# Kernel tuning notes

Hardware: AMD Instinct MI355X
Metric: run time of the kernel (lower is better)

## Reference

```python
import jax, jax.numpy as jnp
from jax import lax

D_MODEL = 1024
BATCH = 2
SEQ = 8192
DEPTH = 4

HEAD_DIM = 128
N_Q_HEADS = 8
N_KV_HEADS = 2
Q_PER_KV = N_Q_HEADS // N_KV_HEADS
ATTN_WIDTH = N_Q_HEADS * HEAD_DIM
KV_WIDTH = N_KV_HEADS * HEAD_DIM
WINDOW = 128
BLOCK = 128
ROPE_THETA = 10000.0

D_RNN = D_MODEL
N_RNN_BLOCKS = 8
RNN_BLOCK_W = D_RNN // N_RNN_BLOCKS
CONV_W = 4
LRU_C = 8.0

N_IN = ATTN_WIDTH + 2 * KV_WIDTH + 2 * D_RNN + 2 * D_MODEL
SPLITS = [ATTN_WIDTH,
          ATTN_WIDTH + KV_WIDTH,
          ATTN_WIDTH + 2 * KV_WIDTH,
          ATTN_WIDTH + 2 * KV_WIDTH + D_RNN,
          ATTN_WIDTH + 2 * KV_WIDTH + 2 * D_RNN,
          ATTN_WIDTH + 2 * KV_WIDTH + 2 * D_RNN + D_MODEL]

N_GROUPS = 4
EXPERTS_PER_GROUP = 8
N_EXPERTS = N_GROUPS * EXPERTS_PER_GROUP
TOP_K = 2
D_EXPERT = 512
MOE_BLOCK = 128

ALPHA = (2 * DEPTH) ** 0.25
BETA = (8 * DEPTH) ** -0.25
LN_EPS = 1e-5


def layer_norm(x, g, b):
    xf = x.astype(jnp.float32)
    mu = xf.mean(-1, keepdims=True)
    var = jnp.square(xf - mu).mean(-1, keepdims=True)
    y = (xf - mu) * lax.rsqrt(var + LN_EPS) * g.astype(jnp.float32) + b.astype(jnp.float32)
    return y.astype(x.dtype)


def rope(t):
    S = t.shape[1]
    inv = ROPE_THETA ** (-jnp.arange(0, HEAD_DIM, 2, dtype=jnp.float32) / HEAD_DIM)
    ang = jnp.arange(S, dtype=jnp.float32)[:, None] * inv[None, :]
    cos = jnp.cos(ang)[None, :, None, :]
    sin = jnp.sin(ang)[None, :, None, :]
    tf = t.astype(jnp.float32)
    t1, t2 = tf[..., : HEAD_DIM // 2], tf[..., HEAD_DIM // 2:]
    return jnp.concatenate([t1 * cos - t2 * sin, t2 * cos + t1 * sin], axis=-1).astype(t.dtype)


def window_attention(q, k, v, sink):
    B, S = q.shape[0], q.shape[1]
    nb = S // BLOCK
    qb = q.reshape(B, nb, BLOCK, N_KV_HEADS, Q_PER_KV, HEAD_DIM)

    def neighbours(t):
        tp = jnp.pad(t, ((0, 0), (BLOCK, BLOCK), (0, 0), (0, 0)))
        tp = tp.reshape(B, nb + 2, BLOCK, N_KV_HEADS, HEAD_DIM)
        return jnp.concatenate([tp[:, :-2], tp[:, 1:-1], tp[:, 2:]], axis=2)

    kw, vw = neighbours(k), neighbours(v)
    s = jnp.einsum('bnqhgd,bnkhd->bnhgqk', qb, kw,
                   preferred_element_type=jnp.float32) * (HEAD_DIM ** -0.5)
    qi = jnp.arange(BLOCK)[:, None]
    kj = jnp.arange(3 * BLOCK)[None, :]
    rel = kj - BLOCK - qi
    kpos = jnp.arange(nb)[:, None, None] * BLOCK + kj[None] - BLOCK
    mask = (jnp.abs(rel) <= WINDOW)[None] & (kpos >= 0) & (kpos < S)
    s = jnp.where(mask[None, :, None, None], s, -1e30)
    sk = sink.astype(jnp.float32).reshape(1, 1, N_KV_HEADS, Q_PER_KV, 1, 1)
    m = jnp.maximum(s.max(-1, keepdims=True), sk)
    p = jnp.exp(s - m)
    denom = p.sum(-1, keepdims=True) + jnp.exp(sk - m)
    p = (p / denom).astype(v.dtype)
    o = jnp.einsum('bnhgqk,bnkhd->bnqhgd', p, vw)
    return o.reshape(B, S, ATTN_WIDTH)


def centred_conv(x, w, b):
    S = x.shape[1]
    left = CONV_W // 2
    xp = jnp.pad(x, ((0, 0), (left, CONV_W - 1 - left), (0, 0)))
    y = xp[:, 0:S] * w[0]
    for tap in range(1, CONV_W):
        y = y + xp[:, tap:tap + S] * w[tap]
    return y + b


def block_diag(x, w, b):
    B, S = x.shape[0], x.shape[1]
    y = jnp.einsum('bsnc,ncd->bsnd', x.reshape(B, S, N_RNN_BLOCKS, RNN_BLOCK_W), w)
    return y.reshape(B, S, D_RNN) + b


def linear_scan(a, u):
    def comb(left, right):
        a1, b1 = left
        a2, b2 = right
        return a1 * a2, a2 * b1 + b2
    _, h = lax.associative_scan(comb, (a, u), axis=1)
    return h


def rg_lru(xc, w_r, b_r, w_i, b_i, lam, reverse):
    r = jax.nn.sigmoid(block_diag(xc, w_r, b_r).astype(jnp.float32))
    i = jax.nn.sigmoid(block_diag(xc, w_i, b_i).astype(jnp.float32))
    log_a = -LRU_C * r * jax.nn.softplus(-lam.astype(jnp.float32))
    a = jnp.exp(log_a)
    mult = jnp.sqrt(-jnp.expm1(2.0 * log_a))
    u = xc.astype(jnp.float32) * i * mult
    if reverse:
        h = jnp.flip(linear_scan(jnp.flip(a, 1), jnp.flip(u, 1)), 1)
    else:
        h = linear_scan(a, u)
    return h


def mixer(x, w_in, w_sink, w_conv, b_conv, w_rec_gate, b_rec_gate, w_in_gate, b_in_gate,
          lru_lambda, w_attn_o, w_rnn_o, w_out):
    B, S = x.shape[0], x.shape[1]
    z = x @ w_in
    q, k, v, xr, yr, ga, gr = jnp.split(z, SPLITS, axis=-1)
    q = rope(q.reshape(B, S, N_Q_HEADS, HEAD_DIM))
    k = rope(k.reshape(B, S, N_KV_HEADS, HEAD_DIM))
    v = v.reshape(B, S, N_KV_HEADS, HEAD_DIM)
    y_attn = window_attention(q, k, v, w_sink) @ w_attn_o

    xc = centred_conv(xr, w_conv, b_conv)
    h = (rg_lru(xc, w_rec_gate[0], b_rec_gate[0], w_in_gate[0], b_in_gate[0], lru_lambda[0], False)
         + rg_lru(xc, w_rec_gate[1], b_rec_gate[1], w_in_gate[1], b_in_gate[1], lru_lambda[1], True))
    y_rnn = (h.astype(x.dtype) * jax.nn.gelu(yr, approximate=True)) @ w_rnn_o

    merged = jax.nn.sigmoid(ga) * y_attn + jax.nn.sigmoid(gr) * y_rnn
    return merged @ w_out


def hier_moe(x, w_rg, b_rg, w_re, b_re, w_g, w_u, w_d):
    B, S, D = x.shape
    T = B * S
    xt = x.reshape(T, D)
    g_prob = jax.nn.softmax((xt @ w_rg + b_rg).astype(jnp.float32), axis=-1)
    g_val, g_idx = lax.top_k(g_prob, 1)
    e_logits = (xt @ w_re + b_re).astype(jnp.float32).reshape(T, N_GROUPS, EXPERTS_PER_GROUP)
    e_in_group = jnp.take_along_axis(e_logits, g_idx[:, :, None], axis=1)[:, 0]
    top_l, top_i = lax.top_k(e_in_group, TOP_K)
    gate = jax.nn.softmax(top_l, axis=-1) * g_val

    eid = (g_idx * EXPERTS_PER_GROUP + top_i).reshape(-1)
    tok = jnp.repeat(jnp.arange(T, dtype=jnp.int32), TOP_K)
    wt = gate.reshape(-1).astype(x.dtype)
    n_assign = T * TOP_K
    order = jnp.argsort(eid)
    se = eid[order]
    counts = jnp.bincount(eid, length=N_EXPERTS)
    starts = jnp.cumsum(counts) - counts
    pcounts = (counts + MOE_BLOCK - 1) // MOE_BLOCK * MOE_BLOCK
    pends = jnp.cumsum(pcounts)
    pstarts = pends - pcounts
    dest = pstarts[se] + jnp.arange(n_assign, dtype=jnp.int32) - starts[se]
    n_blocks = -(-n_assign // MOE_BLOCK) + N_EXPERTS
    n_rows = n_blocks * MOE_BLOCK
    buf_tok = jnp.full((n_rows,), T, jnp.int32).at[dest].set(tok[order])
    buf_w = jnp.zeros((n_rows,), x.dtype).at[dest].set(wt[order])
    block_e = jnp.minimum(jnp.searchsorted(pends, jnp.arange(n_blocks) * MOE_BLOCK, side='right'),
                          N_EXPERTS - 1)
    x_pad = jnp.concatenate([xt, jnp.zeros((1, D), xt.dtype)], axis=0)
    xb = x_pad[buf_tok].reshape(n_blocks, MOE_BLOCK, D)

    def expert_block(args):
        xblk, e = args
        hid = jax.nn.silu(xblk @ w_g[e]) * (xblk @ w_u[e])
        return hid @ w_d[e]

    yb = lax.map(expert_block, (xb, block_e)).reshape(n_rows, D) * buf_w[:, None]
    out = jnp.zeros((T + 1, D), x.dtype).at[buf_tok].add(yb)[:T]
    return out.reshape(B, S, D)


def setup_inputs(seed: int = 0) -> dict:
    key = jax.random.key(seed)
    ks = jax.random.split(key, 24)
    f32 = jnp.float32

    def nrm(k, shape, scale):
        return jax.random.normal(k, shape, f32) * scale

    x = nrm(ks[0], (BATCH, SEQ, D_MODEL), 1.0)
    col_scale = jnp.concatenate([jnp.ones((ATTN_WIDTH + KV_WIDTH,), f32),
                                 jnp.full((KV_WIDTH,), BETA, f32),
                                 jnp.ones((2 * D_RNN + 2 * D_MODEL,), f32)])
    w_in = nrm(ks[1], (DEPTH, D_MODEL, N_IN), D_MODEL ** -0.5) * col_scale
    w_sink = nrm(ks[2], (DEPTH, N_Q_HEADS), 0.5)
    w_conv = nrm(ks[3], (DEPTH, CONV_W, D_RNN), CONV_W ** -0.5)
    b_conv = nrm(ks[4], (DEPTH, D_RNN), 0.02)
    w_rec_gate = nrm(ks[5], (DEPTH, 2, N_RNN_BLOCKS, RNN_BLOCK_W, RNN_BLOCK_W), RNN_BLOCK_W ** -0.5)
    b_rec_gate = nrm(ks[6], (DEPTH, 2, D_RNN), 0.02)
    w_in_gate = nrm(ks[7], (DEPTH, 2, N_RNN_BLOCKS, RNN_BLOCK_W, RNN_BLOCK_W), RNN_BLOCK_W ** -0.5)
    b_in_gate = nrm(ks[8], (DEPTH, 2, D_RNN), 0.02)
    u = jax.random.uniform(ks[9], (DEPTH, 2, D_RNN), f32, 0.9, 0.999)
    s = u ** (1.0 / LRU_C)
    lru_lambda = jnp.log(s) - jnp.log1p(-s)
    w_attn_o = nrm(ks[10], (DEPTH, ATTN_WIDTH, D_MODEL), ATTN_WIDTH ** -0.5 * BETA)
    w_rnn_o = nrm(ks[11], (DEPTH, D_RNN, D_MODEL), D_RNN ** -0.5 * BETA)
    w_out = nrm(ks[12], (DEPTH, D_MODEL, D_MODEL), D_MODEL ** -0.5 * BETA)
    ln_g = 1.0 + nrm(ks[13], (DEPTH, 2, D_MODEL), 0.02)
    ln_b = nrm(ks[14], (DEPTH, 2, D_MODEL), 0.02)
    w_router_group = nrm(ks[15], (DEPTH, D_MODEL, N_GROUPS), D_MODEL ** -0.5)
    b_router_group = nrm(ks[16], (DEPTH, N_GROUPS), 0.01)
    w_router_expert = nrm(ks[17], (DEPTH, D_MODEL, N_EXPERTS), D_MODEL ** -0.5)
    b_router_expert = nrm(ks[18], (DEPTH, N_EXPERTS), 0.01)
    w_exp_gate = nrm(ks[19], (DEPTH, N_EXPERTS, D_MODEL, D_EXPERT), D_MODEL ** -0.5)
    w_exp_up = nrm(ks[20], (DEPTH, N_EXPERTS, D_MODEL, D_EXPERT), D_MODEL ** -0.5 * BETA)
    w_exp_down = nrm(ks[21], (DEPTH, N_EXPERTS, D_EXPERT, D_MODEL), D_EXPERT ** -0.5 * BETA)
    return {"x": x, "w_in": w_in, "w_sink": w_sink, "w_conv": w_conv, "b_conv": b_conv,
            "w_rec_gate": w_rec_gate, "b_rec_gate": b_rec_gate,
            "w_in_gate": w_in_gate, "b_in_gate": b_in_gate, "lru_lambda": lru_lambda,
            "w_attn_o": w_attn_o, "w_rnn_o": w_rnn_o, "w_out": w_out,
            "ln_g": ln_g, "ln_b": ln_b,
            "w_router_group": w_router_group, "b_router_group": b_router_group,
            "w_router_expert": w_router_expert, "b_router_expert": b_router_expert,
            "w_exp_gate": w_exp_gate, "w_exp_up": w_exp_up, "w_exp_down": w_exp_down}


def reference(x, w_in, w_sink, w_conv, b_conv, w_rec_gate, b_rec_gate, w_in_gate, b_in_gate,
              lru_lambda, w_attn_o, w_rnn_o, w_out, ln_g, ln_b,
              w_router_group, b_router_group, w_router_expert, b_router_expert,
              w_exp_gate, w_exp_up, w_exp_down):
    for l in range(DEPTH):
        mix = mixer(x, w_in[l], w_sink[l], w_conv[l], b_conv[l], w_rec_gate[l], b_rec_gate[l],
                    w_in_gate[l], b_in_gate[l], lru_lambda[l], w_attn_o[l], w_rnn_o[l], w_out[l])
        x = layer_norm(ALPHA * x + mix, ln_g[l, 0], ln_b[l, 0])
        ffn = hier_moe(x, w_router_group[l], b_router_group[l], w_router_expert[l], b_router_expert[l],
                       w_exp_gate[l], w_exp_up[l], w_exp_down[l])
        x = layer_norm(ALPHA * x + ffn, ln_g[l, 1], ln_b[l, 1])
    return x
```

## Files before the change

### kernel.hip

```cpp
#include <hip/hip_runtime.h>
#include <hip/hip_bf16.h>
#include <cstdio>
#include <cstdint>

#ifndef MK_ONE_LAUNCH
#define MK_ONE_LAUNCH 1
#endif
#ifndef EN_ATTN
#define EN_ATTN 1
#endif
#ifndef EN_RNN
#define EN_RNN 1
#endif
#ifndef EN_MOE
#define EN_MOE 1
#endif

constexpr int DM = 1024, NBATCH = 2, SEQ = 8192, TOK = NBATCH * SEQ, DEPTH = 4;
constexpr int HD = 128, NQH = 8, NKVH = 2, KVW = NKVH * HD, WIN = 128;
constexpr int NIN = 5632;
constexpr int NEXP = 32, DEXP = 512, MOE_ROWS_MAX = 40960, MOE_TILES_MAX = 160;
constexpr float ALPHA = 1.6817928305074292f;
constexpr float LN_EPS = 1e-5f;
constexpr int CHUNK = 128, NCHUNK = SEQ / CHUNK;
// ... 605 lines not shown

__device__ __forceinline__ void xcd_barrier(const XcdBarrier& b) {
    asm volatile("s_waitcnt vmcnt(0)" ::: "memory");
    __syncthreads();
    if (threadIdx.x == 0) {
        unsigned* bar = b.bar;
        __builtin_amdgcn_s_waitcnt(0);
        unsigned nloc = b.st[0], nx = b.st[1];
        if (nloc == 0u) { xcd_barrier_complete(bar, b.x, nloc, nx); b.st[0] = nloc; b.st[1] = nx; }
        const unsigned old = xb_add(&bar[XB_XSUB(b.x)], 1u);
        const unsigned gen = old / nloc;
        if (old + 1u == (gen + 1u) * nloc) {
            __builtin_amdgcn_fence(__ATOMIC_RELEASE, "agent");
            asm volatile("s_waitcnt vmcnt(0)" ::: "memory");
            const unsigned og = xb_add(&bar[XB_TOP], 1u);
            const unsigned tg = og / nx;
            if (og + 1u == (tg + 1u) * nx) xb_add(&bar[XB_TOPGEN], 1u);
            else XB_SPIN(xb_ld(&bar[XB_TOPGEN]) == tg, bar);
            __builtin_amdgcn_fence(__ATOMIC_ACQUIRE, "agent");
            xb_add(&bar[XB_XGEN(b.x)], 1u);
            asm volatile("s_waitcnt vmcnt(0)" ::: "memory");
        } else {
            XB_SPIN(xb_ld(&bar[XB_XGEN(b.x)]) == gen, bar);
            __builtin_amdgcn_fence(__ATOMIC_ACQUIRE, "agent");
            asm volatile("s_waitcnt vmcnt(0)" ::: "memory");
        }
    }
    __syncthreads();
}
template <int MAP> __device__ __forceinline__ int dest_row(int n, int aux) {
    if (MAP == 1) { if (n >= 1280) return n; const int hb = n & ~127, d = n & 127, dd = d & 63; return hb + 32 * (dd >> 4) + 8 * ((dd >> 2) & 3) + 4 * (d >> 6) + (dd & 3); }
    if (MAP == 2) return 256 * (n >> 7) + 128 * aux + (n & 127);
    return n;
}
template <int MAP> __device__ __forceinline__ void p0_transpose_item(const float* W, int K, int N, bf16raw* WT, int aux, LAS float* scr, int item, int lane, float scale = 1.f) {
    const int nblk = N / 32, kb = item / nblk, nb = item % nblk, k0 = 64 * kb, n0 = 32 * nb;
    float t[32];
#pragma unroll
    for (int i = 0; i < 32; ++i) { const int kk = 2 * i + (lane >> 5); t[i] = __builtin_nontemporal_load(W + (size_t)(k0 + kk) * N + n0 + (lane & 31)); }
#pragma unroll
    for (int i = 0; i < 32; ++i) { const int kk = 2 * i + (lane >> 5); scr[kk * 33 + (lane & 31)] = t[i] * scale; }
    LDS_WAIT(); asm volatile("" ::: "memory");
    const int c = lane & 7;
#pragma unroll
    for (int j = 0; j < 4; ++j) { const int n = (lane >> 3) + 8 * j; const LAS float* s = scr + (8 * c) * 33 + n;
        v4u o; o.x = pk2(s[0 * 33], s[1 * 33]); o.y = pk2(s[2 * 33], s[3 * 33]); o.z = pk2(s[4 * 33], s[5 * 33]); o.w = pk2(s[6 * 33], s[7 * 33]);
        *(v4u*)(WT + (size_t)dest_row<MAP>(n0 + n, aux) * K + k0 + 8 * c) = o; }
    LDS_WAIT(); asm volatile("" ::: "memory");
}
struct Ptrs {
    const float* in[22]; float* out; unsigned char* ws;
};
__device__ __forceinline__ void p0_prologue(const Ptrs& P, LAS unsigned char* lds, int vcu, int G, int wave, int lane) {
    LAS float* scr = (LAS float*)(lds + wave * 16384);
    const int gw = vcu * NWAVES + wave, NGW = G * NWAVES;
    bf16raw* WIN = (bf16raw*)(P.ws + WS_WIN); bf16raw* WAO = (bf16raw*)(P.ws + WS_WAO); bf16raw* WRO = (bf16raw*)(P.ws + WS_WRO); bf16raw* WOUT = (bf16raw*)(P.ws + WS_WOUT);
    bf16raw* WG = (bf16raw*)(P.ws + WS_WG); bf16raw* WGU = (bf16raw*)(P.ws + WS_WGU); bf16raw* WD = (bf16raw*)(P.ws + WS_WD);
    constexpr int I_IN = 16 * (NIN / 32);
    constexpr int I_SQ = 16 * 32;
    constexpr int I_G = 2 * 4;
    constexpr int I_E = 16 * 16;
    constexpr int N_IN = DEPTH * I_IN, N_SQ = DEPTH * I_SQ, N_G = DEPTH * 16 * I_G, N_E = DEPTH * NEXP * I_E;
    constexpr int NITEMS = N_IN + 3 * N_SQ + 2 * N_G + 3 * N_E;
    for (int it = gw; it < NITEMS; it += NGW) {
        int r = it;
        if (r < N_IN) { const int l = r / I_IN; p0_transpose_item<1>(P.in[1] + (size_t)l * DM * NIN, DM, NIN, WIN + (size_t)l * NIN * DM, 0, scr, r % I_IN, lane); continue; } r -= N_IN;
        if (r < N_SQ) { const int l = r / I_SQ; p0_transpose_item<0>(P.in[10] + (size_t)l * DM * DM, DM, DM, WAO + (size_t)l * DM * DM, 0, scr, r % I_SQ, lane); continue; } r -= N_SQ;
        if (r < N_SQ) { const int l = r / I_SQ; p0_transpose_item<0>(P.in[11] + (size_t)l * DM * DM, DM, DM, WRO + (size_t)l * DM * DM, 0, scr, r % I_SQ, lane); continue; } r -= N_SQ;
        if (r < N_SQ) { const int l = r / I_SQ; p0_transpose_item<0>(P.in[12] + (size_t)l * DM * DM, DM, DM, WOUT + (size_t)l * DM * DM, 0, scr, r % I_SQ, lane); continue; } r -= N_SQ;
        if (r < 2 * N_G) { const int gate = r / N_G; r -= gate * N_G; const int mat = r / I_G;
            const int l = mat >> 4, dir = (mat >> 3) & 1, n = mat & 7;
            p0_transpose_item<0>(P.in[gate ? 7 : 5] + (size_t)mat * 16384, 128, 128, WG + ((size_t)((l * 2 + dir) * 2 + gate) * 8 + n) * 16384, 0, scr, r % I_G, lane, -1.4426950408889634f); continue; }     r -= 2 * N_G;
        if (r < 2 * N_E) { const int s = r / N_E; r -= s * N_E; const int le = r / I_E;
            p0_transpose_item<2>(P.in[s ? 20 : 19] + (size_t)le * DM * DEXP, DM, DEXP, WGU + (size_t)le * 1024 * DM, s, scr, r % I_E, lane); continue; } r -= 2 * N_E;
        { const int le = r / I_E; p0_transpose_item<0>(P.in[21] + (size_t)le * DEXP * DM, DEXP, DM, WD + (size_t)le * DM * DEXP, 0, scr, r % I_E, lane); }
    }
    const int gt = gw * 64 + lane, NGT = NGW * 64;
    float* rc = (float*)(P.ws + WS_RCOS); float* rs = (float*)(P.ws + WS_RSIN);
    for (int i = gt; i < SEQ * 64; i += NGT) { const int t = i >> 6, f = i & 63;
        const float inv = (float)pow(10000.0, -(double)f / 64.0); const float ang = (float)t * inv;
        rc[i] = (float)cos((double)ang); rs[i] = (float)sin((double)ang); }
    float* sp = (float*)(P.ws + WS_SP);
    for (int i = gt; i < DEPTH * 2 * 1024; i += NGT) { const double lam = (double)P.in[9][i]; sp[i] = (float)(8.0 * log1p(exp(-lam))); }
    float* wr = (float*)(P.ws + WS_WR);
    for (int i = gt; i < DEPTH * 36 * 1024; i += NGT) { const int l = i / (36 * 1024), o = (i / 1024) % 36, k = i & 1023;
        wr[i] = o < 4 ? P.in[15][((size_t)l * 1024 + k) * 4 + o] : P.in[17][((size_t)l * 1024 + k) * 32 + (o - 4)]; }
    bf16raw* XB = (bf16raw*)(P.ws + WS_XB);
    for (int i = gt; i < TOK * DM / 8; i += NGT) { const f32x4 a = *(const f32x4*)(P.in[0] + (size_t)i * 8), b = *(const f32x4*)(P.in[0] + (size_t)i * 8 + 4);
        v4u o; o.x = pk2(a[0], a[1]); o.y = pk2(a[2], a[3]); o.z = pk2(b[0], b[1]); o.w = pk2(b[2], b[3]); *(v4u*)(XB + (size_t)i * 8) = o; }
}

constexpr int XC_LD = 272;
constexpr int SCAN_XC = 0, SCAN_OUT = 128 * XC_LD, OUT_LD = 528;
typedef float f32x4s __attribute__((ext_vector_type(4)));
__device__ __forceinline__ int xc_off(int row, int chunk) { return row * XC_LD + (((chunk + 4 * (row >> 4)) & 15) << 4); }
constexpr int SCAN_CW = SCAN_OUT + 128 * OUT_LD;
constexpr int LDS_CARRY = 131072 + 1024;
__device__ __forceinline__ void carry_prep(const Ptrs& P, LAS unsigned char* lds, int vcu, int G, int tid) {
    const f32x2* SUMM = (const f32x2*)(P.ws + WS_SUMM);
#pragma unroll 1
    for (int k2 = 0; k2 < 2; ++k2) {
        const int idx = tid + NTHREADS * k2, ui = idx >> 8, dir = (idx >> 7) & 1, chn = idx & 127;
        const int id = vcu + G * ui, b = id >> 9, ch = (id >> 3) & 63, n = id & 7, gc = n * 128 + chn;
        const int nlist = dir == 0 ? ch : (NCHUNK - 1 - ch);
        const f32x2* base = SUMM + ((size_t)((b * 2 + dir) * NCHUNK)) * 1024 + gc;
        float carry = 0.f;
#pragma unroll 1
        for (int i0 = 0; i0 < nlist; i0 += 16) {
            f32x2 s[16];
#pragma unroll
            for (int i = 0; i < 16; ++i) { const int ii = i0 + i; const int ic = ii < NCHUNK ? ii : NCHUNK - 1; const int c2 = dir == 0 ? ic : (NCHUNK - 1 - ic); s[i] = base[(size_t)c2 * 1024]; }
#pragma unroll
            for (int i = 0; i < 16; ++i) { if (i0 + i < nlist) carry = s[i].x * carry + s[i].y; }
        }
        ((LAS float*)(lds + LDS_CARRY))[idx] = carry;
    }
}
template <bool PASS2>
__device__ __forceinline__ void scan_phase(const Ptrs& P, LAS unsigned char* lds, int l, int vcu, int G, int tid, int wave, int lane) {
    const bf16raw* XR = (const bf16raw*)(P.ws + WS_XR);
    const int n = vcu & 7;
    const int col = lane & 15, q = lane >> 4, dcol = 16 * wave + col, gc = n * 128 + dcol;
    const int cg = tid & 15, tl = tid >> 4, c0 = n * 128 + cg * 8;
    if (tid < 160) { const int g2 = tid / 10, part = tid % 10;
        const float* src = part < 8 ? P.in[3] + (size_t)l * 4 * 1024 + (part >> 1) * 1024 + n * 128 + g2 * 8 + (part & 1) * 4 : P.in[4] + (size_t)l * 1024 + n * 128 + g2 * 8 + (part & 1) * 4;
        *(LAS f32x4*)(lds + SCAN_CW + (g2 * 40 + part * 4) * 4) = *(const f32x4*)src; }
    const bf16raw* WG = (const bf16raw*)(P.ws + WS_WG);
    bf16x8 Bf[2][2][4];
    float br[2], bi[2], nsp2[2];
#pragma unroll
    for (int dir = 0; dir < 2; ++dir) {
#pragma unroll
        for (int gate = 0; gate < 2; ++gate)
#pragma unroll
            for (int ks = 0; ks < 4; ++ks) Bf[dir][gate][ks] = *(const bf16x8*)(WG + (((size_t)((l * 2 + dir) * 2 + gate) * 8 + n) * 128 + dcol) * 128 + 32 * ks + 8 * q);
        br[dir] = -1.4426950408889634f * P.in[6][(size_t)(l * 2 + dir) * 1024 + gc]; bi[dir] = -1.4426950408889634f * P.in[8][(size_t)(l * 2 + dir) * 1024 + gc];
        nsp2[dir] = -1.4426950408889634f * ((const float*)(P.ws + WS_SP))[(size_t)(l * 2 + dir) * 1024 + gc];
    }
    bf16x8 Bsel;
    { const int jt = 16 * (wave & 1) + col - 8 * q; v4u w;
      w.x = (jt == 0 ? 0x3F80u : 0u) | (jt == 1 ? 0x3F800000u : 0u); w.y = (jt == 2 ? 0x3F80u : 0u) | (jt == 3 ? 0x3F800000u : 0u);
      w.z = (jt == 4 ? 0x3F80u : 0u) | (jt == 5 ? 0x3F800000u : 0u); w.w = (jt == 6 ? 0x3F80u : 0u) | (jt == 7 ? 0x3F800000u : 0u);
      Bsel = __builtin_bit_cast(bf16x8, w); }
    const int wsel = wave >> 1;
    v4u xraw[7];
#define SCAN_LOAD_ROWS(unit_id) do { const int b_ = (unit_id) >> 9, t0_ = (((unit_id) >> 3) & 63) * CHUNK; _Pragma("unroll") for (int i = 0; i < 7; ++i) { const int t = t0_ + 4 * tl - 2 + i; const int tc = t < 0 ? 0 : (t >= SEQ ? SEQ - 1 : t); \
        v4u raw_ = *(const v4u*)(XR + ((size_t)(b_ * SEQ + tc)) * 1024 + c0); if (t != tc) raw_ = (v4u){0u, 0u, 0u, 0u}; xraw[i] = raw_; } } while (0)
    SCAN_LOAD_ROWS(vcu);
    __syncthreads();
#pragma unroll 1
    for (int k = 0; k < 4; ++k) {
        const int id = vcu + G * k, b = id >> 9, ch = (id >> 3) & 63, t0 = ch * CHUNK;
        v4u ygv[4];
        {
            float w[4][8], bb[8];
            const LAS f32x4* cw = (const LAS f32x4*)(lds + SCAN_CW + cg * 160);
#pragma unroll
            for (int tap = 0; tap < 4; ++tap) { const f32x4 a = cw[2 * tap], c = cw[2 * tap + 1];
                w[tap][0] = a[0]; w[tap][1] = a[1]; w[tap][2] = a[2]; w[tap][3] = a[3]; w[tap][4] = c[0]; w[tap][5] = c[1]; w[tap][6] = c[2]; w[tap][7] = c[3]; }
            { const f32x4 a = cw[8], c = cw[9]; bb[0] = a[0]; bb[1] = a[1]; bb[2] = a[2]; bb[3] = a[3]; bb[4] = c[0]; bb[5] = c[1]; bb[6] = c[2]; bb[7] = c[3]; }
            float xv[7][8];
#pragma unroll
            for (int i = 0; i < 7; ++i) { const v4u raw = xraw[i];
                xv[i][0] = bflo(raw.x); xv[i][1] = bfhi(raw.x); xv[i][2] = bflo(raw.y); xv[i][3] = bfhi(raw.y); xv[i][4] = bflo(raw.z); xv[i][5] = bfhi(raw.z); xv[i][6] = bflo(raw.w); xv[i][7] = bfhi(raw.w); }
#pragma unroll
            for (int j = 0; j < 4; ++j) { float o[8];
#pragma unroll
                for (int e = 0; e < 8; ++e) o[e] = bb[e] + w[0][e] * xv[j][e] + w[1][e] * xv[j + 1][e] + w[2][e] * xv[j + 2][e] + w[3][e] * xv[j + 3][e];
                v4u pk; pk.x = pk2(o[0], o[1]); pk.y = pk2(o[2], o[3]); pk.z = pk2(o[4], o[5]); pk.w = pk2(o[6], o[7]);
                *(LAS v4u*)(lds + SCAN_XC + xc_off(4 * tl + j, cg)) = pk; }
        }
        __syncthreads();
        if (k + 1 < 4) SCAN_LOAD_ROWS(vcu + G * (k + 1));
#pragma unroll
        for (int dir = 0; dir < 2; ++dir) {
            float carry = 0.f, atot = 1.f;
            if (PASS2 && dir == 1) { const bf16raw* YGp = (const bf16raw*)(P.ws + WS_YG);
#pragma unroll
                for (int j = 0; j < 4; ++j) ygv[j] = *(const v4u*)(YGp + ((size_t)(b * SEQ + t0 + 4 * tl + j)) * 1024 + c0); }
            if (PASS2) carry = ((const LAS float*)(lds + LDS_CARRY))[(k * 2 + dir) * 128 + dcol];
#pragma unroll 1
            for (int hh = 0; hh < 2; ++hh) {
                const int tb = 64 * (dir == 0 ? hh : 1 - hh);
                float e1[16], e2[16], xq[16];
#pragma unroll
                for (int i = 0; i < 4; ++i) {
                    const int row = tb + 16 * (col >> 2) + 4 * i + (col & 3);
                    f32x4s accr = {br[dir], br[dir], br[dir], br[dir]}, acci = {bi[dir], bi[dir], bi[dir], bi[dir]}, accx = {0.f, 0.f, 0.f, 0.f};
#pragma unroll
                    for (int ks = 0; ks < 4; ++ks) { const bf16x8 a = *(const LAS bf16x8*)(lds + SCAN_XC + xc_off(row, 4 * ks + q));
                        accr = __builtin_amdgcn_mfma_f32_16x16x32_bf16(a, Bf[dir][0][ks], accr, 0, 0, 0);
                        acci = __builtin_amdgcn_mfma_f32_16x16x32_bf16(a, Bf[dir][1][ks], acci, 0, 0, 0); }
                    { const bf16x8 a = *(const LAS bf16x8*)(lds + SCAN_XC + xc_off(row, 4 * wsel + q)); accx = __builtin_amdgcn_mfma_f32_16x16x32_bf16(a, Bsel, accx, 0, 0, 0); }
#pragma unroll
                    for (int j = 0; j < 4; ++j) { e1[4 * i + j] = accr[j]; e2[4 * i + j] = acci[j]; xq[4 * i + j] = accx[j]; }
                }
                float av[16], uv[16];
#pragma unroll
                for (int t = 0; t < 16; ++t) { e1[t] = __builtin_amdgcn_exp2f(e1[t]); e2[t] = __builtin_amdgcn_exp2f(e2[t]); }
#pragma unroll
                for (int t = 0; t < 16; ++t) { e1[t] = __builtin_amdgcn_rcpf(1.f + e1[t]); e2[t] = __builtin_amdgcn_rcpf(1.f + e2[t]); }
#pragma unroll
                for (int t = 0; t < 16; ++t) av[t] = __builtin_amdgcn_exp2f(nsp2[dir] * e1[t]);
#pragma unroll
                for (int t = 0; t < 16; ++t) uv[t] = xq[t] * e2[t] * __builtin_amdgcn_sqrtf(__builtin_fmaf(-av[t], av[t], 1.f));
                float Pc[16], Sc[16];
                if (dir == 0) { Pc[0] = av[0]; Sc[0] = uv[0];
#pragma unroll
                    for (int t = 1; t < 16; ++t) { Pc[t] = Pc[t - 1] * av[t]; Sc[t] = av[t] * Sc[t - 1] + uv[t]; } }
                else { Pc[15] = av[15]; Sc[15] = uv[15];
#pragma unroll
                    for (int t = 14; t >= 0; --t) { Pc[t] = Pc[t + 1] * av[t]; Sc[t] = av[t] * Sc[t + 1] + uv[t]; } }
                const float Pa = dir == 0 ? Pc[15] : Pc[0], Sa = dir == 0 ? Sc[15] : Sc[0];
                float hs = carry, run = carry;
#pragma unroll
                for (int k = 0; k < 4; ++k) { const int qq = dir == 0 ? k : 3 - k;
                    const float Ak = __shfl(Pa, col + 16 * qq), Hk = __shfl(Sa, col + 16 * qq);
                    if (qq == q) hs = run;
                    run = Ak * run + Hk; atot *= Ak; }
                carry = run;
                if (PASS2) {
#pragma unroll
                    for (int t = 0; t < 16; ++t) { const float h = Sc[t] + Pc[t] * hs;
                        LAS float* op = (LAS float*)(lds + SCAN_OUT + (tb + 16 * q + t) * OUT_LD + dcol * 4);
                        if (dir == 0) *op = h; else *op = *op + h; }
                }
            }
            if (!PASS2) { if (q == 0) ((f32x2*)(P.ws + WS_SUMM))[((size_t)((b * 2 + dir) * NCHUNK + ch)) * 1024 + gc] = (f32x2){atot, carry}; }
        }
        if (PASS2) {
            __syncthreads();
            bf16raw* HG = (bf16raw*)(P.ws + WS_HG);
#pragma unroll
            for (int j = 0; j < 4; ++j) { const int t = t0 + 4 * tl + j; const size_t go = ((size_t)(b * SEQ + t)) * 1024 + c0;
                const f32x4 h0 = *(const LAS f32x4*)(lds + SCAN_OUT + (4 * tl + j) * OUT_LD + cg * 32), h1 = *(const LAS f32x4*)(lds + SCAN_OUT + (4 * tl + j) * OUT_LD + cg * 32 + 16); const v4u yv = ygv[j];
                v4u o; o.x = pk2(h0[0] * bflo(yv.x), h0[1] * bfhi(yv.x)); o.y = pk2(h0[2] * bflo(yv.y), h0[3] * bfhi(yv.y));
                o.z = pk2(h1[0] * bflo(yv.z), h1[1] * bfhi(yv.z)); o.w = pk2(h1[2] * bflo(yv.w), h1[3] * bfhi(yv.w));
                *(v4u*)(HG + go) = o; }
        }
        __syncthreads();
    }
#undef SCAN_LOAD_ROWS
}

__device__ __forceinline__ void ln1_router_phase(const Ptrs& P, LAS unsigned char* lds, int l, int vcu, int G, int tid, int wave, int lane) {
    const float* X1 = (const float*)(P.ws + WS_X1); float* X1O = P.out;
    bf16raw* XB = (bf16raw*)(P.ws + WS_XB);
    const float* gam = P.in[13] + (size_t)(l * 2 + 0) * 1024; const float* bet = P.in[14] + (size_t)(l * 2 + 0) * 1024;
    const float* WR = (const float*)(P.ws + WS_WR) + (size_t)l * 36 * 1024;
    LAS int* lcnt = (LAS int*)lds;
    if (tid < NEXP) lcnt[tid] = 0;
    __syncthreads();
    int* tok_e = (int*)(P.ws + WS_ROUTE + RT_TOKE); int* tok_pos = (int*)(P.ws + WS_ROUTE + RT_TOKPOS); float* tok_w = (float*)(P.ws + WS_ROUTE + RT_TOKW);
    f32x4 gv[4], bv[4];
#pragma unroll
    for (int j = 0; j < 4; ++j) { gv[j] = *(const f32x4*)(gam + 4 * lane + 256 * j); bv[j] = *(const f32x4*)(bet + 4 * lane + 256 * j); }
    const float mybias = lane < 4 ? P.in[16][l * 4 + lane] : (lane < 36 ? P.in[18][l * 32 + lane - 4] : 0.f);
    for (int it = 0; it < 2; ++it) { const int m0 = vcu * 64 + wave * 8 + it * 4;
        f32x4 x[4][4]; float lg[4];
#pragma unroll
        for (int r = 0; r < 4; ++r) {
            const float* row = X1 + (size_t)(m0 + r) * 1024; float* orow = X1O + (size_t)(m0 + r) * 1024; float s = 0.f;
#pragma unroll
            for (int j = 0; j < 4; ++j) { x[r][j] = *(const f32x4*)(row + 4 * lane + 256 * j); s += (x[r][j][0] + x[r][j][1]) + (x[r][j][2] + x[r][j][3]); }
            const float mean = wave_sum(s) * (1.f / 1024.f); float s2 = 0.f;
#pragma unroll
            for (int j = 0; j < 4; ++j) { x[r][j] = x[r][j] - mean; s2 += (x[r][j][0] * x[r][j][0] + x[r][j][1] * x[r][j][1]) + (x[r][j][2] * x[r][j][2] + x[r][j][3] * x[r][j][3]); }
            const float rstd = 1.f / sqrtf(wave_sum(s2) * (1.f / 1024.f) + LN_EPS);
#pragma unroll
            for (int j = 0; j < 4; ++j) { x[r][j] = x[r][j] * rstd * gv[j] + bv[j];
                *(f32x4*)(orow + 4 * lane + 256 * j) = x[r][j];
                v2u o; o.x = pk2(x[r][j][0], x[r][j][1]); o.y = pk2(x[r][j][2], x[r][j][3]);
                *(v2u*)(XB + (size_t)(m0 + r) * 1024 + 4 * lane + 256 * j) = o; }
            lg[r] = 0.f;
        }
#pragma unroll 4
        for (int o = 0; o < 36; ++o) {
            f32x4 w[4];
#pragma unroll
            for (int j = 0; j < 4; ++j) w[j] = *(const f32x4*)(WR + (size_t)o * 1024 + 4 * lane + 256 * j);
#pragma unroll
            for (int r = 0; r < 4; ++r) { float p = 0.f;
#pragma unroll
                for (int j = 0; j < 4; ++j) p += (x[r][j][0] * w[j][0] + x[r][j][1] * w[j][1]) + (x[r][j][2] * w[j][2] + x[r][j][3] * w[j][3]);
                p = wave_sum(p); if (lane == o) lg[r] = p; }
        }
#pragma unroll
        for (int r = 0; r < 4; ++r) {
            const float v = lg[r] + mybias;
            float g[4];
#pragma unroll
            for (int k = 0; k < 4; ++k) g[k] = __shfl(v, k);
            int gi = 0; float gm = g[0];
#pragma unroll
            for (int k = 1; k < 4; ++k) if (g[k] > gm) { gm = g[k]; gi = k; }
            float den = 0.f;
#pragma unroll
            for (int k = 0; k < 4; ++k) den += expf(g[k] - gm);
            const float gval = 1.f / den;
            float e[8];
#pragma unroll
            for (int k = 0; k < 8; ++k) e[k] = __shfl(v, 4 + 8 * gi + k);
            int i1 = 0; float v1 = e[0];
#pragma unroll
            for (int k = 1; k < 8; ++k) if (e[k] > v1) { v1 = e[k]; i1 = k; }
            int i2 = -1; float v2 = 0.f;
#pragma unroll
            for (int k = 0; k < 8; ++k) if (k != i1 && (i2 < 0 || e[k] > v2)) { v2 = e[k]; i2 = k; }
            const float ex = expf(v2 - v1), w1 = gval / (1.f + ex), w2 = gval * ex / (1.f + ex);
            if (lane == 0) { const int m = m0 + r, e1 = gi * 8 + i1, e2 = gi * 8 + i2;
                const int p1 = __hip_atomic_fetch_add(lcnt + e1, 1, __ATOMIC_RELAXED, __HIP_MEMORY_SCOPE_WORKGROUP), p2 = __hip_atomic_fetch_add(lcnt + e2, 1, __ATOMIC_RELAXED, __HIP_MEMORY_SCOPE_WORKGROUP);
                tok_e[2 * m] = e1; tok_pos[2 * m] = p1; tok_w[2 * m] = w1; tok_e[2 * m + 1] = e2; tok_pos[2 * m + 1] = p2; tok_w[2 * m + 1] = w2; }
        }
    }
    __syncthreads();
    if (tid < NEXP) ((int*)(P.ws + WS_ROUTE + RT_BLKCNT))[vcu * NEXP + tid] = lcnt[tid];
    __syncthreads();
}
__device__ __forceinline__ void gather_phase(const Ptrs& P, LAS unsigned char* lds, int l, int vcu, int G, int tid, int wave, int lane) {
    LAS int* ps = (LAS int*)lds;
    const int* blkcnt = (const int*)(P.ws + WS_ROUTE + RT_BLKCNT);
    { const int e = tid & 31, part = tid >> 5; int tot = 0, pre = 0;
#pragma unroll
        for (int i = 0; i < 16; ++i) { const int b2 = part * 16 + i; const int c = blkcnt[b2 * NEXP + e]; tot += c; pre += b2 < vcu ? c : 0; }
        ps[256 + part * 32 + e] = tot; ps[768 + part * 32 + e] = pre; }
    __syncthreads();
    if (tid < NEXP) { int tot = 0, pre = 0;
#pragma unroll
        for (int p2 = 0; p2 < 16; ++p2) { tot += ps[256 + p2 * 32 + tid]; pre += ps[768 + p2 * 32 + tid]; }
        ps[64 + tid] = tot; ps[128 + tid] = pre; }
    __syncthreads();
    if (tid == 0) { int acc = 0; for (int e = 0; e < NEXP; ++e) { ps[e] = acc; acc += (ps[64 + e] + 255) & ~255; } ps[32] = acc; }
    __syncthreads();
    const int* tok_e = (const int*)(P.ws + WS_ROUTE + RT_TOKE); const int* tok_pos = (const int*)(P.ws + WS_ROUTE + RT_TOKPOS); const float* tok_w = (const float*)(P.ws + WS_ROUTE + RT_TOKW);
    int* slot = (int*)(P.ws + WS_ROUTE + RT_SLOT); float* roww = (float*)(P.ws + WS_ROUTE + RT_ROWW); int* tile_e = (int*)(P.ws + WS_ROUTE + RT_TILEE);
    const bf16raw* XB = (const bf16raw*)(P.ws + WS_XB); bf16raw* XS = (bf16raw*)(P.ws + WS_XS);
    for (int i = 0; i < 16; ++i) { const int a = vcu * 128 + wave * 16 + i;
        const int e = tok_e[a], dest = ps[e] + ps[128 + e] + tok_pos[a];
        const v4u* src = (const v4u*)(XB + (size_t)(a >> 1) * 1024); v4u* dst = (v4u*)(XS + (size_t)dest * 1024);
        const v4u a0 = src[lane], a1 = src[64 + lane]; dst[lane] = a0; dst[64 + lane] = a1;
        if (lane == 0) { slot[dest] = a; roww[dest] = tok_w[a]; }
    }
    const int total = ps[32];
    for (int r = (vcu * NTHREADS + tid); r < total; r += G * NTHREADS) {
        int e = 0;
#pragma unroll 1
        for (int k = 1; k < NEXP; ++k) if (r >= ps[k]) e = k;
        if (r - ps[e] >= ps[64 + e]) { slot[r] = -1; roww[r] = 0.f; }
    }
    if (vcu == 0) {
        const int nt = total >> 8;
        for (int t = tid; t < nt; t += NTHREADS) { int e = 0;
#pragma unroll 1
            for (int k = 1; k < NEXP; ++k) if (t * 256 >= ps[k]) e = k;
            tile_e[t] = e; }
        if (tid == 0) tile_e[MOE_TILES_MAX] = nt;
    }
    __syncthreads();
}
__device__ __forceinline__ void ln2_phase(const Ptrs& P, int l, float* dstf, bool use_moe, int vcu, int G, int wave, int lane) {
    const float* X1 = P.out; bf16raw* XB = (bf16raw*)(P.ws + WS_XB); const bf16raw* YB = (const bf16raw*)(P.ws + WS_YB);
    const float* gam = P.in[13] + (size_t)(l * 2 + 1) * 1024; const float* bet = P.in[14] + (size_t)(l * 2 + 1) * 1024;
    const int gw = vcu * NWAVES + wave, NGW = G * NWAVES;
    f32x4 gv[4], bv[4];
#pragma unroll
    for (int j = 0; j < 4; ++j) { gv[j] = *(const f32x4*)(gam + 4 * lane + 256 * j); bv[j] = *(const f32x4*)(bet + 4 * lane + 256 * j); }
    for (int m = gw; m < TOK; m += NGW) {
        f32x4 x[4]; float s = 0.f;
#pragma unroll
        for (int j = 0; j < 4; ++j) { x[j] = *(const f32x4*)(X1 + (size_t)m * 1024 + 4 * lane + 256 * j) * ALPHA;
            if (use_moe) { const v2u y0 = *(const v2u*)(YB + (size_t)(2 * m) * 1024 + 4 * lane + 256 * j), y1 = *(const v2u*)(YB + (size_t)(2 * m + 1) * 1024 + 4 * lane + 256 * j);
                x[j][0] += bflo(y0.x) + bflo(y1.x); x[j][1] += bfhi(y0.x) + bfhi(y1.x); x[j][2] += bflo(y0.y) + bflo(y1.y); x[j][3] += bfhi(y0.y) + bfhi(y1.y); }
            s += (x[j][0] + x[j][1]) + (x[j][2] + x[j][3]); }
        const float mean = wave_sum(s) * (1.f / 1024.f); float s2 = 0.f;
#pragma unroll
        for (int j = 0; j < 4; ++j) { x[j] = x[j] - mean; s2 += (x[j][0] * x[j][0] + x[j][1] * x[j][1]) + (x[j][2] * x[j][2] + x[j][3] * x[j][3]); }
        const float rstd = 1.f / sqrtf(wave_sum(s2) * (1.f / 1024.f) + LN_EPS);
#pragma unroll
        for (int j = 0; j < 4; ++j) { x[j] = x[j] * rstd * gv[j] + bv[j];
            *(f32x4*)(dstf + (size_t)m * 1024 + 4 * lane + 256 * j) = x[j];
            v2u o; o.x = pk2(x[j][0], x[j][1]); o.y = pk2(x[j][2], x[j][3]);
            *(v2u*)(XB + (size_t)m * 1024 + 4 * lane + 256 * j) = o; }
    }
}
__device__ __forceinline__ void resid_only_phase(const Ptrs& P, const float* xin, int vcu, int G, int wave, int lane) {
    float* X1 = (float*)(P.ws + WS_X1); const int gt = (vcu * NWAVES + wave) * 64 + lane, NGT = G * NTHREADS;
    for (int i = gt; i < TOK * DM / 4; i += NGT) *(f32x4*)(X1 + (size_t)i * 4) = *(const f32x4*)(xin + (size_t)i * 4) * ALPHA;
}

constexpr int N_PHASES = 1 + 10 * DEPTH;
#ifndef ONLY_S
#define ONLY_S -1
#endif
#define PH_ON(k) (ONLY_S < 0 || ONLY_S == (k))
#ifndef REP_MASK
#define REP_MASK 0
#endif
#define REPS(bit) (((REP_MASK >> (bit)) & 1) ? 2 : 1)
// ... 154 lines not shown
```

Before: 3.631 ms.

## Compute MoE router logits with split-bf16 MFMA instead of scalar wave reductions

The router logit computation in the LN1 phase moves from per-lane FMA dot products with a wave_sum shuffle per output onto 16x16x32 bf16 MFMA instructions. Emulated fp32 accuracy comes from splitting both activations and router weights into hi and lo bf16 parts and using three MFMAs. Normalized rows are staged in swizzled LDS. Per-wave partial sums are reduced through LDS, and the top-k selection is done by 32 threads per pass. This removes the serialized shuffle reductions, but adds several block-wide barriers, LDS traffic, and a small accuracy change from the hi/lo approximation, which could flip near-tied routing decisions.

Result: faster. 3.432 ms (-5.5%).

```diff
diff --git a/kernel.hip b/kernel.hip
--- a/kernel.hip
+++ b/kernel.hip
@@ -711,9 +711,10 @@
         rc[i] = (float)cos((double)ang); rs[i] = (float)sin((double)ang); }
     float* sp = (float*)(P.ws + WS_SP);
     for (int i = gt; i < DEPTH * 2 * 1024; i += NGT) { const double lam = (double)P.in[9][i]; sp[i] = (float)(8.0 * log1p(exp(-lam))); }
-    float* wr = (float*)(P.ws + WS_WR);
-    for (int i = gt; i < DEPTH * 36 * 1024; i += NGT) { const int l = i / (36 * 1024), o = (i / 1024) % 36, k = i & 1023;
-        wr[i] = o < 4 ? P.in[15][((size_t)l * 1024 + k) * 4 + o] : P.in[17][((size_t)l * 1024 + k) * 32 + (o - 4)]; }
+    bf16raw* wrh = (bf16raw*)(P.ws + WS_WR); bf16raw* wrl = wrh + (size_t)DEPTH * 48 * 1024;
+    for (int i = gt; i < DEPTH * 48 * 1024; i += NGT) { const int l = i / (48 * 1024), o = (i / 1024) % 48, k = i & 1023;
+        const float w = o < 4 ? P.in[15][((size_t)l * 1024 + k) * 4 + o] : (o < 36 ? P.in[17][((size_t)l * 1024 + k) * 32 + (o - 4)] : 0.f);
+        const unsigned h = f2bf(w); wrh[i] = (bf16raw)h; wrl[i] = (bf16raw)f2bf(w - __builtin_bit_cast(float, h << 16)); }
     bf16raw* XB = (bf16raw*)(P.ws + WS_XB);
     for (int i = gt; i < TOK * DM / 8; i += NGT) { const f32x4 a = *(const f32x4*)(P.in[0] + (size_t)i * 8), b = *(const f32x4*)(P.in[0] + (size_t)i * 8 + 4);
         v4u o; o.x = pk2(a[0], a[1]); o.y = pk2(a[2], a[3]); o.z = pk2(b[0], b[1]); o.w = pk2(b[2], b[3]); *(v4u*)(XB + (size_t)i * 8) = o; }
@@ -872,77 +873,101 @@
 #undef SCAN_LOAD_ROWS
 }
 
+constexpr int RT_XH = 0, RT_XL = 65536;
+constexpr int RT_PART = 0, RT_LOGIT = 49152;
 __device__ __forceinline__ void ln1_router_phase(const Ptrs& P, LAS unsigned char* lds, int l, int vcu, int G, int tid, int wave, int lane) {
     const float* X1 = (const float*)(P.ws + WS_X1); float* X1O = P.out;
     bf16raw* XB = (bf16raw*)(P.ws + WS_XB);
     const float* gam = P.in[13] + (size_t)(l * 2 + 0) * 1024; const float* bet = P.in[14] + (size_t)(l * 2 + 0) * 1024;
-    const float* WR = (const float*)(P.ws + WS_WR) + (size_t)l * 36 * 1024;
-    LAS int* lcnt = (LAS int*)lds;
+    const bf16raw* WRH = (const bf16raw*)(P.ws + WS_WR) + (size_t)l * 48 * 1024; const bf16raw* WRL = WRH + (size_t)DEPTH * 48 * 1024;
+    LAS int* lcnt = (LAS int*)(lds + LDS_CARRY);
     if (tid < NEXP) lcnt[tid] = 0;
-    __syncthreads();
     int* tok_e = (int*)(P.ws + WS_ROUTE + RT_TOKE); int* tok_pos = (int*)(P.ws + WS_ROUTE + RT_TOKPOS); float* tok_w = (float*)(P.ws + WS_ROUTE + RT_TOKW);
     f32x4 gv[4], bv[4];
 #pragma unroll
     for (int j = 0; j < 4; ++j) { gv[j] = *(const f32x4*)(gam + 4 * lane + 256 * j); bv[j] = *(const f32x4*)(bet + 4 * lane + 256 * j); }
-    const float mybias = lane < 4 ? P.in[16][l * 4 + lane] : (lane < 36 ? P.in[18][l * 32 + lane - 4] : 0.f);
-    for (int it = 0; it < 2; ++it) { const int m0 = vcu * 64 + wave * 8 + it * 4;
-        f32x4 x[4][4]; float lg[4];
+    const int col = lane & 15, q = lane >> 4;
+#pragma unroll 1
+    for (int pass = 0; pass < 2; ++pass) {
+        const int mb = vcu * 64 + pass * 32;
 #pragma unroll
         for (int r = 0; r < 4; ++r) {
-            const float* row = X1 + (size_t)(m0 + r) * 1024; float* orow = X1O + (size_t)(m0 + r) * 1024; float s = 0.f;
-#pragma unroll
-            for (int j = 0; j < 4; ++j) { x[r][j] = *(const f32x4*)(row + 4 * lane + 256 * j); s += (x[r][j][0] + x[r][j][1]) + (x[r][j][2] + x[r][j][3]); }
+            const int lr = wave * 4 + r; const size_t go = (size_t)(mb + lr) * 1024;
+            f32x4 x[4]; float s = 0.f;
+#pragma unroll
+            for (int j = 0; j < 4; ++j) { x[j] = *(const f32x4*)(X1 + go + 4 * lane + 256 * j); s += (x[j][0] + x[j][1]) + (x[j][2] + x[j][3]); }
             const float mean = wave_sum(s) * (1.f / 1024.f); float s2 = 0.f;
 #pragma unroll
-            for (int j = 0; j < 4; ++j) { x[r][j] = x[r][j] - mean; s2 += (x[r][j][0] * x[r][j][0] + x[r][j][1] * x[r][j][1]) + (x[r][j][2] * x[r][j][2] + x[r][j][3] * x[r][j][3]); }
+            for (int j = 0; j < 4; ++j) { x[j] = x[j] - mean; s2 += (x[j][0] * x[j][0] + x[j][1] * x[j][1]) + (x[j][2] * x[j][2] + x[j][3] * x[j][3]); }
             const float rstd = 1.f / sqrtf(wave_sum(s2) * (1.f / 1024.f) + LN_EPS);
 #pragma unroll
-            for (int j = 0; j < 4; ++j) { x[r][j] = x[r][j] * rstd * gv[j] + bv[j];
-                *(f32x4*)(orow + 4 * lane + 256 * j) = x[r][j];
-                v2u o; o.x = pk2(x[r][j][0], x[r][j][1]); o.y = pk2(x[r][j][2], x[r][j][3]);
-                *(v2u*)(XB + (size_t)(m0 + r) * 1024 + 4 * lane + 256 * j) = o; }
-            lg[r] = 0.f;
+            for (int j = 0; j < 4; ++j) { x[j] = x[j] * rstd * gv[j] + bv[j];
+                *(f32x4*)(X1O + go + 4 * lane + 256 * j) = x[j];
+                const unsigned h0 = f2bf(x[j][0]), h1 = f2bf(x[j][1]), h2 = f2bf(x[j][2]), h3 = f2bf(x[j][3]);
+                v2u hv; hv.x = h0 | (h1 << 16); hv.y = h2 | (h3 << 16);
+                *(v2u*)(XB + go + 4 * lane + 256 * j) = hv;
+                v2u lv; lv.x = pk2(x[j][0] - __builtin_bit_cast(float, h0 << 16), x[j][1] - __builtin_bit_cast(float, h1 << 16)); lv.y = pk2(x[j][2] - __builtin_bit_cast(float, h2 << 16), x[j][3] - __builtin_bit_cast(float, h3 << 16));
+                const int off = lr * 2048 + (((32 * j + (lane >> 1)) ^ (lr & 15)) << 4) + (lane & 1) * 8;
+                *(LAS v2u*)(lds + RT_XH + off) = hv; *(LAS v2u*)(lds + RT_XL + off) = lv; }
         }
-#pragma unroll 4
-        for (int o = 0; o < 36; ++o) {
-            f32x4 w[4];
-#pragma unroll
-            for (int j = 0; j < 4; ++j) w[j] = *(const f32x4*)(WR + (size_t)o * 1024 + 4 * lane + 256 * j);
-#pragma unroll
-            for (int r = 0; r < 4; ++r) { float p = 0.f;
-#pragma unroll
-                for (int j = 0; j < 4; ++j) p += (x[r][j][0] * w[j][0] + x[r][j][1] * w[j][1]) + (x[r][j][2] * w[j][2] + x[r][j][3] * w[j][3]);
-                p = wave_sum(p); if (lane == o) lg[r] = p; }
+        bf16x8 Bh[4][3], Bl[4][3];
+#pragma unroll
+        for (int ks = 0; ks < 4; ++ks)
+#pragma unroll
+            for (int nt = 0; nt < 3; ++nt) { const size_t wo = (size_t)(16 * nt + col) * 1024 + 32 * (wave * 4 + ks) + 8 * q;
+                Bh[ks][nt] = *(const bf16x8*)(WRH + wo); Bl[ks][nt] = *(const bf16x8*)(WRL + wo); }
+        __syncthreads();
+        f32x4 acc[2][3];
+#pragma unroll
+        for (int m = 0; m < 2; ++m)
+#pragma unroll
+            for (int nt = 0; nt < 3; ++nt) acc[m][nt] = (f32x4){0.f, 0.f, 0.f, 0.f};
+#pragma unroll
+        for (int ks = 0; ks < 4; ++ks)
+#pragma unroll
+            for (int m = 0; m < 2; ++m) { const int row = 16 * m + col; const int off = row * 2048 + (((4 * (wave * 4 + ks) + q) ^ (row & 15)) << 4);
+                const bf16x8 ah = *(const LAS bf16x8*)(lds + RT_XH + off), al = *(const LAS bf16x8*)(lds + RT_XL + off);
+#pragma unroll
+                for (int nt = 0; nt < 3; ++nt) { acc[m][nt] = __builtin_amdgcn_mfma_f32_16x16x32_bf16(ah, Bh[ks][nt], acc[m][nt], 0, 0, 0);
+                    acc[m][nt] = __builtin_amdgcn_mfma_f32_16x16x32_bf16(al, Bh[ks][nt], acc[m][nt], 0, 0, 0);
+                    acc[m][nt] = __builtin_amdgcn_mfma_f32_16x16x32_bf16(ah, Bl[ks][nt], acc[m][nt], 0, 0, 0); } }
+        __syncthreads();
+#pragma unroll
+        for (int m = 0; m < 2; ++m)
+#pragma unroll
+            for (int nt = 0; nt < 3; ++nt) *(LAS f32x4*)(lds + RT_PART + ((wave * 6 + m * 3 + nt) * 256 + lane * 4) * 4) = acc[m][nt];
+        __syncthreads();
+#pragma unroll
+        for (int i = 0; i < 3; ++i) { const int idx = tid + NTHREADS * i, t = idx >> 8, p = idx & 255; float s = 0.f;
+#pragma unroll
+            for (int w = 0; w < 8; ++w) s += *(const LAS float*)(lds + RT_PART + ((w * 6 + t) * 256 + p) * 4);
+            const int ll = p >> 2, j = p & 3, token = 16 * (t / 3) + 4 * (ll >> 4) + j, o = 16 * (t % 3) + (ll & 15);
+            const float bias = o < 4 ? P.in[16][l * 4 + o] : (o < 36 ? P.in[18][l * 32 + o - 4] : 0.f);
+            *(LAS float*)(lds + RT_LOGIT + (token * 48 + o) * 4) = s + bias; }
+        __syncthreads();
+        if (tid < 32) {
+            const LAS float* lg = (const LAS float*)(lds + RT_LOGIT + tid * 192);
+            int gi = 0; float gm = lg[0];
+#pragma unroll
+            for (int k = 1; k < 4; ++k) { const float v = lg[k]; if (v > gm) { gm = v; gi = k; } }
+            float den = 0.f;
+#pragma unroll
+            for (int k = 0; k < 4; ++k) den += expf(lg[k] - gm);
+            const float gval = 1.f / den;
+            const LAS float* eg = lg + 4 + 8 * gi;
+            int i1 = 0; float v1 = eg[0];
+#pragma unroll
+            for (int k = 1; k < 8; ++k) { const float v = eg[k]; if (v > v1) { v1 = v; i1 = k; } }
+            int i2 = -1; float v2 = 0.f;
+#pragma unroll
+            for (int k = 0; k < 8; ++k) { const float v = eg[k]; if (k != i1 && (i2 < 0 || v > v2)) { v2 = v; i2 = k; } }
+            const float ex = expf(v2 - v1), w1 = gval / (1.f + ex), w2 = gval * ex / (1.f + ex);
+            const int m = mb + tid, e1 = gi * 8 + i1, e2 = gi * 8 + i2;
+            const int p1 = __hip_atomic_fetch_add(lcnt + e1, 1, __ATOMIC_RELAXED, __HIP_MEMORY_SCOPE_WORKGROUP), p2 = __hip_atomic_fetch_add(lcnt + e2, 1, __ATOMIC_RELAXED, __HIP_MEMORY_SCOPE_WORKGROUP);
+            tok_e[2 * m] = e1; tok_pos[2 * m] = p1; tok_w[2 * m] = w1; tok_e[2 * m + 1] = e2; tok_pos[2 * m + 1] = p2; tok_w[2 * m + 1] = w2;
         }
-#pragma unroll
-        for (int r = 0; r < 4; ++r) {
-            const float v = lg[r] + mybias;
-            float g[4];
-#pragma unroll
-            for (int k = 0; k < 4; ++k) g[k] = __shfl(v, k);
-            int gi = 0; float gm = g[0];
-#pragma unroll
-            for (int k = 1; k < 4; ++k) if (g[k] > gm) { gm = g[k]; gi = k; }
-            float den = 0.f;
-#pragma unroll
-            for (int k = 0; k < 4; ++k) den += expf(g[k] - gm);
-            const float gval = 1.f / den;
-            float e[8];
-#pragma unroll
-            for (int k = 0; k < 8; ++k) e[k] = __shfl(v, 4 + 8 * gi + k);
-            int i1 = 0; float v1 = e[0];
-#pragma unroll
-            for (int k = 1; k < 8; ++k) if (e[k] > v1) { v1 = e[k]; i1 = k; }
-            int i2 = -1; float v2 = 0.f;
-#pragma unroll
-            for (int k = 0; k < 8; ++k) if (k != i1 && (i2 < 0 || e[k] > v2)) { v2 = e[k]; i2 = k; }
-            const float ex = expf(v2 - v1), w1 = gval / (1.f + ex), w2 = gval * ex / (1.f + ex);
-            if (lane == 0) { const int m = m0 + r, e1 = gi * 8 + i1, e2 = gi * 8 + i2;
-                const int p1 = __hip_atomic_fetch_add(lcnt + e1, 1, __ATOMIC_RELAXED, __HIP_MEMORY_SCOPE_WORKGROUP), p2 = __hip_atomic_fetch_add(lcnt + e2, 1, __ATOMIC_RELAXED, __HIP_MEMORY_SCOPE_WORKGROUP);
-                tok_e[2 * m] = e1; tok_pos[2 * m] = p1; tok_w[2 * m] = w1; tok_e[2 * m + 1] = e2; tok_pos[2 * m + 1] = p2; tok_w[2 * m + 1] = w2; }
-        }
-    }
-    __syncthreads();
+        __syncthreads();
+    }
     if (tid < NEXP) ((int*)(P.ws + WS_ROUTE + RT_BLKCNT))[vcu * NEXP + tid] = lcnt[tid];
     __syncthreads();
 }
```
